# Performance work log

Measured on AMD Instinct MI355X. Metric: run time of the kernel, lower is better.

The kernel has to match this reference:

```python
"""Two layers of a hybrid streaming encoder with parallel head groups (Hymba-style), run for two request groups with the same weights.

Each layer: h = h + W_out( concat[ mixer_A(xn), mixer_B(xn) ] ), where xn = RMSNorm(h) and one combined input projection W_in feeds both mixers.
  mixer A (short gated convolution, 1024 channels): y_A = B * conv3_causal(C * X) * silu(Z_A)
  mixer B (gated DeltaNet, 8 heads x 128): causal conv4 + SiLU on q/k/v, L2-normalised q/k, beta = sigmoid(.),
    per-head decay g = -exp(A_log) * softplus(a + dt_bias); S_t = exp(g_t) (I - beta_t k_t k_t^T) S_{t-1} + beta_t k_t v_t^T,
    o_t = S_t^T q_t (exact chunked WY form), then RMSNorm(o) * w * silu(Z_B).
16 learned meta tokens are prepended to each new stream (group i) and dropped from the output; final RMSNorm.

Inputs:
  x_prompt       (BATCH, SEQ, D_MODEL)          first frames of new streams (positions 0..SEQ-1)
  x_sample       (DEC_BATCH, DEC_SEQ, D_MODEL)  next frames of running streams (positions PAST_LEN..)
  state_conv_a   (DEPTH, DEC_BATCH, 2, 1024)    last 2 conv-input rows (C*X) of mixer A
  state_conv_qkv (DEPTH, DEC_BATCH, 3, 3072)    last 3 pre-conv q|k|v rows of mixer B
  state_delta    (DEPTH, DEC_BATCH, 8, 128, 128) gated-delta state S (key dim x value dim)
  weights: meta_tokens (16, D), norm_w (DEPTH, D), w_in (DEPTH, D, 8208), conv_a_w (DEPTH, 3, 1024),
    conv_qkv_w (DEPTH, 4, 3072), a_log (DEPTH, 8), dt_bias (DEPTH, 8), o_norm_w (DEPTH, 128),
    w_out (DEPTH, 2048, D), final_norm_w (D,)
Output tuple:
  (y_prompt (BATCH, SEQ, D_MODEL), y_sample (DEC_BATCH, DEC_SEQ, D_MODEL),
   prompt_conv_a (DEPTH, BATCH, 2, 1024), prompt_conv_qkv (DEPTH, BATCH, 3, 3072), prompt_delta (DEPTH, BATCH, 8, 128, 128),
   sample_conv_a (DEPTH, DEC_BATCH, 2, 1024), sample_conv_qkv (DEPTH, DEC_BATCH, 3, 3072), sample_delta (DEPTH, DEC_BATCH, 8, 128, 128))
"""
import math
import jax, jax.numpy as jnp
from jax import lax
import numpy as np

D_MODEL = 2048
BATCH = 4
SEQ = 8192
DEPTH = 2
DEC_BATCH = 8
DEC_SEQ = 64

CHUNK = 64
N_META = 16
D_CONV_BR = 1024
CONV_A_W = 3
N_HEADS = 8
HEAD_DIM = 128
D_DELTA = N_HEADS * HEAD_DIM
D_QKV = 3 * D_DELTA
CONV_QKV_W = 4
D_MIX = D_CONV_BR + D_DELTA
PROJ_SIZES = (D_CONV_BR, D_CONV_BR, D_CONV_BR, D_CONV_BR, D_QKV, D_DELTA, N_HEADS, N_HEADS)
D_PROJ = sum(PROJ_SIZES)
PROJ_CUTS = [int(c) for c in np.cumsum(PROJ_SIZES)[:-1]]
EPS = 1e-6


def _rmsnorm(x, w):
    xf = x.astype(jnp.float32)
    y = xf * lax.rsqrt(jnp.mean(xf * xf, axis=-1, keepdims=True) + EPS) * w.astype(jnp.float32)
    return y.astype(x.dtype)


def _l2norm(x):
    return x * lax.rsqrt(jnp.sum(x * x, axis=-1, keepdims=True) + EPS)


def _causal_conv(u_full, w):
    width = w.shape[0]
    l = u_full.shape[1] - width + 1
    out = u_full[:, 0:l] * w[0]
    for j in range(1, width):
        out = out + u_full[:, j:j + l] * w[j]
    return out


def _gdn_chunked(q, k, v, g, beta, s0, chunk):
    """Exact gated delta rule in chunked WY form.
    q, k: (B, L, H, DK) (q pre-scaled), v: (B, L, H, DV), g, beta: (B, L, H), s0: (B, H, DK, DV); L % chunk == 0.
    Returns final state (B, H, DK, DV) and outputs (B, L, H, DV)."""
    b, l, h, _ = q.shape
    n = l // chunk

    def blk(t):
        t = t.reshape((b, n, chunk, h) + t.shape[3:])
        return jnp.moveaxis(t, (1, 3), (0, 2))

    qc, kc, vc, bc = blk(q), blk(k), blk(v), blk(beta)
    gc = jnp.cumsum(blk(g), axis=-1)
    idx = jnp.arange(chunk)
    causal = idx[:, None] >= idx[None, :]
    strict = idx[:, None] > idx[None, :]
    decay = jnp.exp(jnp.where(causal, gc[..., :, None] - gc[..., None, :], -jnp.inf))
    kk = jnp.einsum('nbhid,nbhjd->nbhij', kc * bc[..., None], kc) * decay
    eye = jnp.eye(chunk, dtype=kk.dtype)
    a_mat = jnp.where(strict, kk, 0.0) + eye
    t_mat = lax.linalg.triangular_solve(a_mat, jnp.broadcast_to(eye, a_mat.shape),
                                        left_side=True, lower=True, unit_diagonal=True)
    u = jnp.einsum('nbhij,nbhjd->nbhid', t_mat, vc * bc[..., None])
    w = jnp.einsum('nbhij,nbhjd->nbhid', t_mat, kc * (bc * jnp.exp(gc))[..., None])
    qk = jnp.einsum('nbhid,nbhjd->nbhij', qc, kc) * decay

    def step(s, inp):
        q_i, k_i, u_i, w_i, g_i, qk_i = inp
        v_new = u_i - jnp.einsum('bhcd,bhde->bhce', w_i, s)
        o = (jnp.einsum('bhcd,bhde->bhce', q_i * jnp.exp(g_i)[..., None], s)
             + jnp.einsum('bhij,bhje->bhie', qk_i, v_new))
        g_last = g_i[..., -1]
        s = (s * jnp.exp(g_last)[..., None, None]
             + jnp.einsum('bhcd,bhce->bhde', k_i * jnp.exp(g_last[..., None] - g_i)[..., None], v_new))
        return s, o

    s_fin, o = lax.scan(step, s0, (qc, kc, u, w, gc, qk))
    o = jnp.moveaxis(o, (0, 2), (1, 3)).reshape(b, l, h, v.shape[-1])
    return s_fin, o


def _layer(h, conv_a_prev, conv_qkv_prev, s_prev, n_meta,
           norm_w, w_in, conv_a_w, conv_qkv_w, a_log, dt_bias, o_norm_w, w_out):
    dt = h.dtype
    f32 = jnp.float32
    b, l, _ = h.shape
    xn = _rmsnorm(h, norm_w)
    proj = jnp.einsum('bld,dp->blp', xn, w_in)
    a_b, a_c, a_x, a_z, qkv, z_b, b_logit, a_logit = jnp.split(proj, PROJ_CUTS, axis=-1)

    u_full = jnp.concatenate([conv_a_prev.astype(dt), a_c * a_x], axis=1)
    y_a = a_b * _causal_conv(u_full, conv_a_w) * jax.nn.silu(a_z)
    new_conv_a = u_full[:, -(CONV_A_W - 1):]

    qkv_full = jnp.concatenate([conv_qkv_prev.astype(dt), qkv], axis=1)
    new_conv_qkv = qkv_full[:, -(CONV_QKV_W - 1):]
    qkv_c = jax.nn.silu(_causal_conv(qkv_full, conv_qkv_w)).astype(f32)
    q, k, v = jnp.split(qkv_c, 3, axis=-1)
    q = _l2norm(q.reshape(b, l, N_HEADS, HEAD_DIM)) * (HEAD_DIM ** -0.5)
    k = _l2norm(k.reshape(b, l, N_HEADS, HEAD_DIM))
    v = v.reshape(b, l, N_HEADS, HEAD_DIM)
    beta = jax.nn.sigmoid(b_logit.astype(f32))
    g = -jnp.exp(a_log.astype(f32)) * jax.nn.softplus(a_logit.astype(f32) + dt_bias.astype(f32))
    s = s_prev.astype(f32)
    if n_meta > 0:
        s, o_meta = _gdn_chunked(q[:, :n_meta], k[:, :n_meta], v[:, :n_meta],
                                 g[:, :n_meta], beta[:, :n_meta], s, n_meta)
        s, o_rest = _gdn_chunked(q[:, n_meta:], k[:, n_meta:], v[:, n_meta:],
                                 g[:, n_meta:], beta[:, n_meta:], s, CHUNK)
        o = jnp.concatenate([o_meta, o_rest], axis=1)
    else:
        s, o = _gdn_chunked(q, k, v, g, beta, s, min(l, CHUNK))
    o = _rmsnorm(o, o_norm_w) * jax.nn.silu(z_b.astype(f32).reshape(b, l, N_HEADS, HEAD_DIM))
    y_b = o.reshape(b, l, D_DELTA).astype(dt)

    y = jnp.einsum('blm,md->bld', jnp.concatenate([y_a, y_b], axis=-1), w_out)
    return h + y, new_conv_a, new_conv_qkv, s.astype(dt)


def setup_inputs(seed: int = 0) -> dict:
    key = jax.random.key(seed)
    ks = jax.random.split(key, 16)
    f32 = jnp.float32
    nrm = jax.random.normal
    x_prompt = nrm(ks[0], (BATCH, SEQ, D_MODEL), f32)
    x_sample = nrm(ks[1], (DEC_BATCH, DEC_SEQ, D_MODEL), f32)
    state_conv_a = nrm(ks[2], (DEPTH, DEC_BATCH, CONV_A_W - 1, D_CONV_BR), f32)
    state_conv_qkv = nrm(ks[3], (DEPTH, DEC_BATCH, CONV_QKV_W - 1, D_QKV), f32)
    state_delta = 0.1 * nrm(ks[4], (DEPTH, DEC_BATCH, N_HEADS, HEAD_DIM, HEAD_DIM), f32)
    meta_tokens = nrm(ks[5], (N_META, D_MODEL), f32)
    norm_w = 1.0 + 0.02 * nrm(ks[6], (DEPTH, D_MODEL), f32)
    w_in = nrm(ks[7], (DEPTH, D_MODEL, D_PROJ), f32) * (D_MODEL ** -0.5)
    conv_a_w = nrm(ks[8], (DEPTH, CONV_A_W, D_CONV_BR), f32) * (CONV_A_W ** -0.5)
    conv_qkv_w = nrm(ks[9], (DEPTH, CONV_QKV_W, D_QKV), f32) * (CONV_QKV_W ** -0.5)
    a_log = jnp.log(jax.random.uniform(ks[10], (DEPTH, N_HEADS), f32, 1.0, 16.0))
    dt0 = jnp.exp(jax.random.uniform(ks[11], (DEPTH, N_HEADS), f32, math.log(1e-3), math.log(1e-1)))
    dt_bias = dt0 + jnp.log(-jnp.expm1(-dt0))
    o_norm_w = 1.0 + 0.02 * nrm(ks[12], (DEPTH, HEAD_DIM), f32)
    w_out = nrm(ks[13], (DEPTH, D_MIX, D_MODEL), f32) * (D_MIX ** -0.5)
    final_norm_w = 1.0 + 0.02 * nrm(ks[14], (D_MODEL,), f32)
    return {"x_prompt": x_prompt, "x_sample": x_sample,
            "state_conv_a": state_conv_a, "state_conv_qkv": state_conv_qkv, "state_delta": state_delta,
            "meta_tokens": meta_tokens, "norm_w": norm_w, "w_in": w_in, "conv_a_w": conv_a_w,
            "conv_qkv_w": conv_qkv_w, "a_log": a_log, "dt_bias": dt_bias, "o_norm_w": o_norm_w,
            "w_out": w_out, "final_norm_w": final_norm_w}


def reference(x_prompt, x_sample, state_conv_a, state_conv_qkv, state_delta,
              meta_tokens, norm_w, w_in, conv_a_w, conv_qkv_w, a_log, dt_bias, o_norm_w,
              w_out, final_norm_w):
    dt = x_prompt.dtype
    b = x_prompt.shape[0]
    meta = jnp.broadcast_to(meta_tokens.astype(dt)[None], (b, N_META, D_MODEL))
    hp = jnp.concatenate([meta, x_prompt], axis=1)
    hs = x_sample
    zero_a = jnp.zeros((b, CONV_A_W - 1, D_CONV_BR), dt)
    zero_qkv = jnp.zeros((b, CONV_QKV_W - 1, D_QKV), dt)
    zero_s = jnp.zeros((b, N_HEADS, HEAD_DIM, HEAD_DIM), jnp.float32)
    p_a, p_qkv, p_s, s_a, s_qkv, s_s = [], [], [], [], [], []
    for layer in range(DEPTH):
        wts = (norm_w[layer], w_in[layer], conv_a_w[layer], conv_qkv_w[layer],
               a_log[layer], dt_bias[layer], o_norm_w[layer], w_out[layer])
        hp, ca, cq, st = _layer(hp, zero_a, zero_qkv, zero_s, N_META, *wts)
        p_a.append(ca); p_qkv.append(cq); p_s.append(st)
        hs, ca, cq, st = _layer(hs, state_conv_a[layer], state_conv_qkv[layer], state_delta[layer], 0, *wts)
        s_a.append(ca); s_qkv.append(cq); s_s.append(st)
    y_prompt = _rmsnorm(hp[:, N_META:], final_norm_w)
    y_sample = _rmsnorm(hs, final_norm_w)
    return (y_prompt, y_sample, jnp.stack(p_a), jnp.stack(p_qkv), jnp.stack(p_s),
            jnp.stack(s_a), jnp.stack(s_qkv), jnp.stack(s_s))
```

## Files before the change

kernel.hip:

```cpp
#include <hip/hip_runtime.h>
#include <hip/hip_bf16.h>
#include <hip/hip_cooperative_groups.h>
#include <cstdio>
namespace cg = cooperative_groups;

typedef unsigned short u16;
using bf16x8 = __attribute__((ext_vector_type(8))) short;
using f32x4 = __attribute__((ext_vector_type(4))) float;

constexpr int DM = 2048;
constexpr int NP = 8208;
constexpr int NPP = 8448;
constexpr int TP = 8208;
constexpr int ROWS_P = 4 * TP;
constexpr int ROWS = ROWS_P + 512;
constexpr int ROWSP = 33536;
constexpr int NCHUNK = 524;
constexpr int NITEM = NCHUNK * 8;
constexpr float EPS = 1e-6f;

constexpr long OFF_WTIN = 0;
constexpr long OFF_WTOUT = OFF_WTIN + 2L * NPP * DM * 2;
constexpr long OFF_HB = OFF_WTOUT + 2L * DM * DM * 2;
constexpr long OFF_PROJ = OFF_HB + (long)ROWSP * DM * 2;
constexpr long OFF_YMIX = OFF_PROJ + (long)ROWS * NP * 2;
constexpr long OFF_SUMSQ = OFF_YMIX + (long)ROWSP * DM * 2;
constexpr long OFF_EGL = OFF_SUMSQ + 3L * ROWSP * 4;
constexpr long OFF_QK = OFF_EGL + 16896;
constexpr long OFF_UT = OFF_QK + (long)NITEM * 4096 * 2;
constexpr long OFF_BAR = OFF_UT + (long)NITEM * 8192 * 2;
constexpr long WS_END = OFF_BAR + 16384;
constexpr long OOFF_W = 0;
constexpr long OOFF_QG = OOFF_W + (long)NITEM * 8192 * 2;
constexpr long OOFF_KPT = OOFF_QG + (long)NITEM * 8192 * 2;
constexpr long YS_OFF = 67108864L;
constexpr long PCA_OFF = YS_OFF + 1048576L;
constexpr long PCQ_OFF = PCA_OFF + 16384L;
constexpr long PD_OFF = PCQ_OFF + 73728L;
constexpr long SCA_OFF = PD_OFF + 1048576L;
constexpr long SCQ_OFF = SCA_OFF + 32768L;
constexpr long SD_OFF = SCQ_OFF + 147456L;

struct Params {
  const float *xp, *xs, *sca, *scq, *sdel, *meta, *normw, *win, *cvaw, *cvqw, *alog, *dtb, *onw, *wout, *fnw;
  float* out;
  unsigned char* ws;
};

typedef __bf16 bf16x2_t __attribute__((ext_vector_type(2)));
typedef float f32x2_t __attribute__((ext_vector_type(2)));
__device__ __forceinline__ unsigned pack2(float a, float b) {
#if defined(__HIP_DEVICE_COMPILE__)
  f32x2_t v = {a, b};
  return __builtin_bit_cast(unsigned, __builtin_convertvector(v, bf16x2_t));
#else
  return 0u;
#endif
}
__device__ __forceinline__ u16 f2bf(float f) { return (u16)(pack2(f, 0.f) & 0xffffu); }
__device__ __forceinline__ int opaque_tid() { int t; asm volatile("v_mov_b32 %0, %1" : "=v"(t) : "v"((int)threadIdx.x)); return t; }
__device__ __forceinline__ float bf2f(u16 h) { return __uint_as_float(((unsigned)h) << 16); }
__device__ __forceinline__ uint2 pack4(float a, float b, float c, float d) { return make_uint2(pack2(a, b), pack2(c, d)); }
__device__ __forceinline__ void unpack4(uint2 v, float* o) {
  o[0] = __uint_as_float(v.x << 16); o[1] = __uint_as_float(v.x & 0xffff0000u);
  o[2] = __uint_as_float(v.y << 16); o[3] = __uint_as_float(v.y & 0xffff0000u);
}
__device__ __forceinline__ void unpack8(uint4 v, float* o) {
  o[0] = __uint_as_float(v.x << 16); o[1] = __uint_as_float(v.x & 0xffff0000u);
  o[2] = __uint_as_float(v.y << 16); o[3] = __uint_as_float(v.y & 0xffff0000u);
  o[4] = __uint_as_float(v.z << 16); o[5] = __uint_as_float(v.z & 0xffff0000u);
  o[6] = __uint_as_float(v.w << 16); o[7] = __uint_as_float(v.w & 0xffff0000u);
}
__device__ __forceinline__ float silu_f(float x) { return x * __frcp_rn(1.f + __expf(-x)); }
__device__ __forceinline__ f32x4 mfma16(bf16x8 a, bf16x8 b, f32x4 c) {
  return __builtin_amdgcn_mfma_f32_16x16x32_bf16(a, b, c, 0, 0, 0);
}
__device__ __forceinline__ bf16x8 ldfrag(const u16* base, int stride, int row, int k) {
  return *reinterpret_cast<const bf16x8*>(base + row * stride + k);
}

__device__ __forceinline__ void l2_touch(const void* ptr) {
  (void)ptr;
}
__device__ __forceinline__ unsigned touch_ld(const void* ptr) { return *reinterpret_cast<const unsigned*>(ptr); }
__device__ __forceinline__ void touch_use(unsigned& acc, unsigned v) { asm volatile("v_add_u32 %0, %0, %1" : "+v"(acc) : "v"(v)); }

__device__ __forceinline__ f32x4 mm16(const float* X, int xr, int xc, const float* Y, int yr, int yc, int kn, int fr, int fq) {
  f32x4 c = {0.f, 0.f, 0.f, 0.f};
  for (int k0 = 0; k0 < kn; k0 += 4) {
    const float a = X[(xr + fr) * 68 + xc + k0 + fq];
    const float b = Y[(yr + k0 + fq) * 68 + yc + fr];
    c = __builtin_amdgcn_mfma_f32_16x16x4f32(a, b, c, 0, 0, 0);
  }
  return c;
}

__device__ __forceinline__ void transpose_tiles(const float* __restrict__ src, u16* __restrict__ dst, const float* __restrict__ scale,
                                                int nsrc, int ntile_n, unsigned char* smem, int widx, int wcnt) {
  float* tile = (float*)smem;
  const int tid = opaque_tid();
  const int ntiles = 32 * ntile_n;
  for (int t = widx; t < ntiles; t += wcnt) {
    const int kt = t & 31, nt = t >> 5;
    const int k0 = kt * 64, n0 = nt * 64;
    {
      const int nl = tid & 63, kb = tid >> 6;
#pragma unroll
      for (int it = 0; it < 8; ++it) {
        const int kl = kb + it * 8;
        const int n = n0 + nl;
        float v = 0.f;
        if (n < nsrc) v = src[(long)(k0 + kl) * nsrc + n] * (scale ? scale[k0 + kl] : 1.f);
        tile[kl * 65 + nl] = v;
      }
    }
    __syncthreads();
    {
      const int nl = tid >> 3, kg = tid & 7;
      float v[8];
#pragma unroll
      for (int e = 0; e < 8; ++e) v[e] = tile[(kg * 8 + e) * 65 + nl];
      uint4 o;
      o.x = pack2(v[0], v[1]); o.y = pack2(v[2], v[3]); o.z = pack2(v[4], v[5]); o.w = pack2(v[6], v[7]);
      *reinterpret_cast<uint4*>(dst + (long)(n0 + nl) * DM + k0 + kg * 8) = o;
    }
    __syncthreads();
  }
}

__device__ __forceinline__ void phase_prep(const Params& p, unsigned char* smem) {
  const int tid = opaque_tid(), wv = tid >> 6, lane = tid & 63;
  u16* hb = (u16*)(p.ws + OFF_HB);
  float* sumsq = (float*)(p.ws + OFF_SUMSQ);
  for (int r = blockIdx.x * 8 + wv; r < ROWSP; r += gridDim.x * 8) {
    const float* src = nullptr;
    if (r < ROWS_P) {
      const int b = r / TP, t = r - b * TP;
      src = (t < 16) ? (p.meta + (long)t * DM) : (p.xp + ((long)b * 8192 + (t - 16)) * DM);
    } else if (r < ROWS) {
      src = p.xs + (long)(r - ROWS_P) * DM;
    }
    float ss = 0.f;
#pragma unroll
    for (int i = 0; i < 8; ++i) {
      const int c = (i * 64 + lane) * 4;
      float4 v = make_float4(0.f, 0.f, 0.f, 0.f);
      if (src) v = *reinterpret_cast<const float4*>(src + c);
      ss += v.x * v.x + v.y * v.y + v.z * v.z + v.w * v.w;
      *reinterpret_cast<uint2*>(hb + (long)r * DM + c) = pack4(v.x, v.y, v.z, v.w);
    }
#pragma unroll
    for (int o = 32; o > 0; o >>= 1) ss += __shfl_xor(ss, o);
    if (lane == 0) sumsq[r] = ss;
  }
  for (long i = (long)blockIdx.x * 512 + tid; i < 2L * ROWSP; i += (long)gridDim.x * 512) sumsq[ROWSP + i] = 0.f;
  transpose_tiles(p.win, (u16*)(p.ws + OFF_WTIN), p.normw, NP, NPP / 64, smem, blockIdx.x, gridDim.x);
  transpose_tiles(p.wout, (u16*)(p.ws + OFF_WTOUT), nullptr, DM, DM / 64, smem, blockIdx.x, gridDim.x);
}

constexpr int BM = 256, BK = 64, HALF = 128, HT = HALF * BK;

__device__ __forceinline__ int lds_byte(int r, int c) {
  int st = (r >> 4) * 2 + (c >> 5), rr = r & 15, cc = c & 31, ob = rr * 64 + cc * 2;
  return st * 1024 + (ob ^ (((ob >> 9) & 1) << 5));
}
__device__ __forceinline__ void stage_rc(int b, int& R, int& C) {
  int st = b / 1024, sb = b % 1024, swz = sb ^ (((sb >> 9) & 1) << 5);
  R = (st >> 1) * 16 + swz / 64; C = (st & 1) * 32 + (swz % 64) / 2;
}

template <int EPI>
__device__ __forceinline__ void gemm_phase(const Params& p, int layer, unsigned char* smem) {
  typedef __hip_bfloat16 bf16;
  bf16* shm = (bf16*)smem;
  const bf16* A = (const bf16*)(p.ws + (EPI == 1 ? OFF_HB : OFF_YMIX));
  const bf16* Bt = (EPI == 1) ? (const bf16*)(p.ws + OFF_WTIN) + (long)layer * NPP * DM
                              : (const bf16*)(p.ws + OFF_WTOUT) + (long)layer * DM * DM;
  constexpr int K = DM;
  constexpr int nM = ROWSP / BM;
  constexpr int nN = (EPI == 1) ? NPP / BM : DM / BM;
  constexpr int WGM = 4;
  constexpr int nwg = nM * nN;
#define SA(b, h) (shm + ((b) * 2 + (h)) * HT)
#define SB(b, h) (shm + (4 + (b) * 2 + (h)) * HT)
#define OA(b, h) ((((b) * 2 + (h)) * HT) * 2)
#define OB(b, h) (((4 + (b) * 2 + (h)) * HT) * 2)
#define STAGE(PO, BASE, br, kt) do { const char* _ub = (const char*)(BASE) + ((long)(br) * K + (long)(kt) * BK) * 2; \
      asm volatile("s_add_u32 m0, %0, %3\n\ts_nop 0\n\tglobal_load_lds_dwordx4 %1, %2" :: "s"(ldsw), "v"(soff0), "s"(_ub), "n"(PO) : "memory", "scc"); \
      asm volatile("s_add_u32 m0, %0, %3\n\ts_nop 0\n\tglobal_load_lds_dwordx4 %1, %2" :: "s"(ldsw), "v"(soff1), "s"(_ub), "n"((PO) + 8192) : "memory", "scc"); } while (0)
#define LDA(dst, b, h) for (int m = 0; m < 4; ++m) for (int k = 0; k < 2; ++k) \
    dst[m][k] = *reinterpret_cast<const bf16x8*>((char*)SA(b, h) + lds_byte(wr * 64 + m * 16 + fr, k * 32 + fq * 8))
#define LDB(dst, b, h) for (int n = 0; n < 2; ++n) for (int k = 0; k < 2; ++k) \
    dst[n][k] = *reinterpret_cast<const bf16x8*>((char*)SB(b, h) + lds_byte(wc * 32 + n * 16 + fr, k * 32 + fq * 8))
#define MMA(ai, bj, At, Bt_) do { __builtin_amdgcn_s_setprio(1); \
    for (int m = 0; m < 4; ++m) for (int n = 0; n < 2; ++n) for (int k = 0; k < 2; ++k) \
      acc[ai][bj][m][n] = __builtin_amdgcn_mfma_f32_16x16x32_bf16(At[m][k], Bt_[n][k], acc[ai][bj][m][n], 0, 0, 0); \
    __builtin_amdgcn_s_setprio(0); } while (0)
#define WAIT_V(n) asm volatile("s_waitcnt vmcnt(" #n ")" ::: "memory")
#define WAIT_L(n) asm volatile("s_waitcnt lgkmcnt(" #n ")" ::: "memory")
#define BAR __builtin_amdgcn_s_barrier()
#define SCHED __builtin_amdgcn_sched_barrier(0)

  const int gtid = opaque_tid() & 511;
  const int wid = __builtin_amdgcn_readfirstlane(gtid >> 6), lane = gtid & 63, wr = wid >> 2, wc = wid & 3, fr = lane & 15, fq = lane >> 4;
  unsigned soff0, soff1;
  { int _r, _c; stage_rc(gtid * 16, _r, _c); soff0 = (unsigned)(_r * K + _c) * 2u;
    stage_rc(gtid * 16 + 8192, _r, _c); soff1 = (unsigned)(_r * K + _c) * 2u; }
  const unsigned ldsw = (unsigned)(size_t)((__attribute__((address_space(3))) unsigned char*)smem) + (unsigned)wid * 1024u;
  int gdim = (int)gridDim.x;
  asm volatile("" : "+s"(gdim));
  int vb = blockIdx.x;
  if ((gdim & 7) == 0) vb = (blockIdx.x & 7) * (gdim >> 3) + (blockIdx.x >> 3);
  constexpr int nig = WGM * nN;
#define TILE_RC(wg, BR, BC) do { const int gid_ = (wg) / nig, fm_ = gid_ * WGM, gsz_ = min(nM - fm_, WGM); \
    BC = (fm_ + (((wg) % nig) % gsz_)) * BM; BR = (((wg) % nig) / gsz_) * BM; } while (0)
  int brow = 0, bcol = 0;
  if (vb < nwg) {
    TILE_RC(vb, brow, bcol);
    STAGE(OB(0, 0), A, bcol, 0); STAGE(OA(0, 0), Bt, brow, 0);
    STAGE(OB(0, 1), A, bcol + HALF, 0); STAGE(OA(0, 1), Bt, brow + HALF, 0);
  }
  for (int wgid = vb; wgid < nwg; wgid += gdim) {
    f32x4 acc[2][2][4][2] = {};
    bf16x8 At[4][2], B0[2][2], B1[2][2];
    constexpr int nt = K / BK;
    if (wr == 1) BAR;
    WAIT_V(4); BAR;
    STAGE(OB(1, 0), A, bcol, 1); STAGE(OA(1, 0), Bt, brow, 1); STAGE(OB(1, 1), A, bcol + HALF, 1);
    WAIT_V(6); BAR;
    for (int t = 0; t < nt - 2; t += 2) {
      LDB(B0, 0, 0); SCHED; LDA(At, 0, 0); STAGE(OA(1, 1), Bt, brow + HALF, t + 1);
      WAIT_L(8); BAR; WAIT_L(0); MMA(0, 0, At, B0); BAR; SCHED;
      LDB(B1, 0, 1); STAGE(OB(0, 0), A, bcol, t + 2);
      BAR; WAIT_L(0); MMA(0, 1, At, B1); BAR;
      LDA(At, 0, 1); STAGE(OA(0, 0), Bt, brow, t + 2);
      BAR; WAIT_L(0); MMA(1, 0, At, B0); BAR; SCHED;
      STAGE(OB(0, 1), A, bcol + HALF, t + 2);
      WAIT_V(6); BAR; MMA(1, 1, At, B1); BAR;
      LDB(B0, 1, 0); SCHED; LDA(At, 1, 0); STAGE(OA(0, 1), Bt, brow + HALF, t + 2);
      WAIT_L(8); BAR; WAIT_L(0); MMA(0, 0, At, B0); BAR; SCHED;
      LDB(B1, 1, 1); STAGE(OB(1, 0), A, bcol, t + 3);
      BAR; WAIT_L(0); MMA(0, 1, At, B1); BAR;
      LDA(At, 1, 1); STAGE(OA(1, 0), Bt, brow, t + 3);
      BAR; WAIT_L(0); MMA(1, 0, At, B0); BAR; SCHED;
      STAGE(OB(1, 1), A, bcol + HALF, t + 3);
      WAIT_V(6); BAR; MMA(1, 1, At, B1); BAR;
    }
    { LDB(B0, 0, 0); LDA(At, 0, 0); STAGE(OA(1, 1), Bt, brow + HALF, nt - 1);
      BAR; WAIT_L(0); MMA(0, 0, At, B0); BAR;
      LDB(B1, 0, 1); BAR; WAIT_L(0); MMA(0, 1, At, B1); BAR;
      LDA(At, 0, 1); WAIT_V(4); BAR; WAIT_L(0); MMA(1, 0, At, B0); MMA(1, 1, At, B1); BAR; }
    { LDB(B0, 1, 0); LDA(At, 1, 0); WAIT_V(2); BAR; WAIT_L(0); MMA(0, 0, At, B0); BAR;
      LDB(B1, 1, 1); WAIT_V(0); BAR; WAIT_L(0); MMA(0, 1, At, B1); BAR;
      LDA(At, 1, 1); BAR; WAIT_L(0); MMA(1, 0, At, B0); MMA(1, 1, At, B1); BAR; }
    if (wr == 0) BAR;
    const int erow = brow, ecol = bcol;
    if (wgid + gdim < nwg) {
      TILE_RC(wgid + gdim, brow, bcol);
      STAGE(OB(0, 0), A, bcol, 0); STAGE(OA(0, 0), Bt, brow, 0);
      STAGE(OB(0, 1), A, bcol + HALF, 0); STAGE(OA(0, 1), Bt, brow + HALF, 0);
    }
    if (EPI == 1) {
      u16* proj = (u16*)(p.ws + OFF_PROJ);
      const float* sumsq = (const float*)(p.ws + OFF_SUMSQ) + (long)layer * ROWSP;
#pragma unroll
      for (int bj = 0; bj < 2; ++bj)
#pragma unroll
        for (int n = 0; n < 2; ++n) {
          const int tok = ecol + bj * HALF + wc * 32 + n * 16 + fr;
          if (tok < ROWS) {
            const float rs = rsqrtf(sumsq[tok] * (1.f / DM) + EPS);
            u16* prow = proj + (long)tok * NP;
#pragma unroll
            for (int ai = 0; ai < 2; ++ai)
#pragma unroll
              for (int m = 0; m < 4; ++m) {
                const int n0 = erow + ai * HALF + wr * 64 + m * 16 + fq * 4;
                if (n0 < NP)
                  *reinterpret_cast<uint2*>(prow + n0) = pack4(acc[ai][bj][m][n][0] * rs, acc[ai][bj][m][n][1] * rs,
                                                                acc[ai][bj][m][n][2] * rs, acc[ai][bj][m][n][3] * rs);
              }
          }
        }
    } else {
      u16* hb = (u16*)(p.ws + OFF_HB);
      float* sumsq = (float*)(p.ws + OFF_SUMSQ) + (long)(EPI == 2 ? 1 : 2) * ROWSP;
#pragma unroll
      for (int bj = 0; bj < 2; ++bj)
#pragma unroll
        for (int n = 0; n < 2; ++n) {
          const int tok = ecol + bj * HALF + wc * 32 + n * 16 + fr;
          float* dst = nullptr;
          if (EPI == 3) {
            if (tok < ROWS_P) {
              const int b = tok / TP, t = tok - b * TP;
              if (t >= 16) dst = p.out + ((long)b * 8192 + (t - 16)) * DM;
            } else if (tok < ROWS) {
              dst = p.out + YS_OFF + (long)(tok - ROWS_P) * DM;
            }
          }
          u16* hrow = hb + (long)tok * DM;
          float rsum = 0.f;
#pragma unroll
          for (int ai = 0; ai < 2; ++ai)
#pragma unroll
            for (int m = 0; m < 4; ++m) {
              const int n0 = erow + ai * HALF + wr * 64 + m * 16 + fq * 4;
              float r4[4];
              unpack4(*reinterpret_cast<const uint2*>(hrow + n0), r4);
              float v[4];
#pragma unroll
              for (int j = 0; j < 4; ++j) { v[j] = acc[ai][bj][m][n][j] + r4[j]; rsum += v[j] * v[j]; }
              if (EPI == 2) *reinterpret_cast<uint2*>(hrow + n0) = pack4(v[0], v[1], v[2], v[3]);
              else if (dst) *reinterpret_cast<float4*>(dst + n0) = make_float4(v[0], v[1], v[2], v[3]);
            }
          rsum += __shfl_xor(rsum, 16); rsum += __shfl_xor(rsum, 32);
          if (fq == 0) atomicAdd(&sumsq[tok], rsum);
        }
    }
  }
  __syncthreads();
  if (EPI == 2) {
    const int rem = nwg % gdim;
    const int widx = (vb >= rem) ? vb - rem : -1, wcnt = gdim - rem;
    if (wcnt <= 0) {
      transpose_tiles(p.win + (long)DM * NP, (u16*)(p.ws + OFF_WTIN) + (long)NPP * DM, p.normw + DM, NP, NPP / 64, smem, vb, gdim);
      transpose_tiles(p.wout + (long)DM * DM, (u16*)(p.ws + OFF_WTOUT) + (long)DM * DM, nullptr, DM, DM / 64, smem, vb, gdim);
    } else if (widx >= 0) {
      transpose_tiles(p.win + (long)DM * NP, (u16*)(p.ws + OFF_WTIN) + (long)NPP * DM, p.normw + DM, NP, NPP / 64, smem, widx, wcnt);
      transpose_tiles(p.wout + (long)DM * DM, (u16*)(p.ws + OFF_WTOUT) + (long)DM * DM, nullptr, DM, DM / 64, smem, widx, wcnt);
    }
  }
#undef TILE_RC
#undef SA
#undef SB
#undef OA
#undef OB
#undef STAGE
#undef LDA
#undef LDB
#undef MMA
}

#define XB_TMO      128
#define XB_XCNT(j)  (256  + 64 * (j))
#define XB_XSUB(j)  (1280 + 64 * (j))
#define XB_XGEN(j)  (2304 + 64 * (j))
#define XB_TOP      3328
#define XB_TOPGEN   3392
#define XCD_BAR_WORDS 3456
#define XB_SPIN_CAP (1u << 18)
#define LAS __attribute__((address_space(3)))
__device__ __forceinline__ unsigned xb_ld(unsigned* p)              { return __hip_atomic_load(p, __ATOMIC_RELAXED, __HIP_MEMORY_SCOPE_AGENT); }
__device__ __forceinline__ unsigned xb_add(unsigned* p, unsigned v) { return __hip_atomic_fetch_add(p, v, __ATOMIC_RELAXED, __HIP_MEMORY_SCOPE_AGENT); }
__device__ __forceinline__ unsigned xb_xcc_id() { return (unsigned)__builtin_amdgcn_s_getreg((3 << 11) | 20) & 0xFu; }
#define XB_SPIN(cond, bar) do { unsigned _sp = 0; while (cond) { __builtin_amdgcn_s_sleep(1); \
    if ((++_sp & 255u) == 0u) { if (xb_ld(&(bar)[XB_TMO])) break; if (_sp > XB_SPIN_CAP) { atomicAdd(&(bar)[XB_TMO], 1u); break; } } } } while (0)
struct XcdBarrier { unsigned* bar; unsigned x; volatile LAS unsigned* st; };
__device__ __forceinline__ XcdBarrier xcd_barrier_post(unsigned* bar, volatile LAS unsigned* st) {
  XcdBarrier b; b.bar = bar; b.x = xb_xcc_id(); b.st = st;
  if (threadIdx.x == 0) (void)xb_add(&bar[XB_XCNT(b.x)], 1u);
  return b;
}
__device__ __forceinline__ void xcd_barrier_complete(unsigned* bar, unsigned x, unsigned& nloc, unsigned& nx) {
  const unsigned G = gridDim.x * gridDim.y * gridDim.z;
  unsigned sum, cnt, mine, sp = 0u;
  for (;;) {
    sum = 0u; cnt = 0u; mine = 0u;
#pragma unroll
    for (unsigned j = 0; j < 16; ++j) { const unsigned c = xb_ld(&bar[XB_XCNT(j)]); sum += c; cnt += (c > 0u) ? 1u : 0u; mine = (j == x) ? c : mine; }
    if (sum == G) break;
    __builtin_amdgcn_s_sleep(1);
    if ((++sp & 255u) == 0u) { if (xb_ld(&bar[XB_TMO])) break; if (sp > XB_SPIN_CAP) { atomicAdd(&bar[XB_TMO], 1u); break; } }
  }
  nloc = mine > 0u ? mine : 1u; nx = cnt > 0u ? cnt : 1u;
}
__device__ __forceinline__ void xcd_barrier(const XcdBarrier& b) {
  asm volatile("s_waitcnt vmcnt(0)" ::: "memory");
  __syncthreads();
  if (threadIdx.x == 0) {
    unsigned* bar = b.bar;
    __builtin_amdgcn_s_waitcnt(0);
    unsigned nloc = b.st[0], nx = b.st[1];
    if (nloc == 0u) { xcd_barrier_complete(bar, b.x, nloc, nx); b.st[0] = nloc; b.st[1] = nx; }
    const unsigned old = xb_add(&bar[XB_XSUB(b.x)], 1u);
    const unsigned gen = old / nloc;
    if (old + 1u == (gen + 1u) * nloc) {
      __builtin_amdgcn_fence(__ATOMIC_RELEASE, "agent");
      asm volatile("s_waitcnt vmcnt(0)" ::: "memory");
      const unsigned og = xb_add(&bar[XB_TOP], 1u);
      const unsigned tg = og / nx;
      if (og + 1u == (tg + 1u) * nx) xb_add(&bar[XB_TOPGEN], 1u);
      else XB_SPIN(xb_ld(&bar[XB_TOPGEN]) == tg, bar);
      __builtin_amdgcn_fence(__ATOMIC_ACQUIRE, "agent");
      xb_add(&bar[XB_XGEN(b.x)], 1u);
      asm volatile("s_waitcnt vmcnt(0)" ::: "memory");
    } else {
      XB_SPIN(xb_ld(&bar[XB_XGEN(b.x)]) == gen, bar);
      __builtin_amdgcn_fence(__ATOMIC_ACQUIRE, "agent");
      asm volatile("s_waitcnt vmcnt(0)" ::: "memory");
    }
  }
  __syncthreads();
}

__device__ __forceinline__ void chunk_geom(int cid, int& row0, int& nvalid, int& prevmode, int& sidx, bool& lastc) {
  if (cid < 516) {
    const int s = cid / 129, c = cid - s * 129;
    sidx = s; lastc = (c == 128);
    if (c == 0) { row0 = s * TP; nvalid = 16; prevmode = 0; }
    else { row0 = s * TP + 16 + (c - 1) * 64; nvalid = 64; prevmode = 1; }
  } else {
    sidx = cid - 516; row0 = ROWS_P + sidx * 64; nvalid = 64; prevmode = 2; lastc = true;
  }
}

__device__ __forceinline__ long item_slot(int cid, int h) {
  if (cid < 516) { const int s = cid / 129, c = cid - s * 129; return (long)((s * 8 + h) * 129 + c); }
  return (long)(4128 + (cid - 516) * 8 + h);
}

__device__ __forceinline__ void chunk_prep(const Params& p, int layer, int item, int nitem, unsigned char* smem) {
  const int tid = opaque_tid() & 511, wv = __builtin_amdgcn_readfirstlane(tid >> 6), lane = tid & 63, fr = lane & 15, fq = lane >> 4;
  const int cid = item >> 3, h = item & 7;
  int row0, nvalid, prevmode, sidx; bool lastc;
  chunk_geom(cid, row0, nvalid, prevmode, sidx, lastc);
  u16* sKB = (u16*)smem;
  u16* sK = sKB + 64 * 136;
  u16* sQ = sK + 64 * 136;
  u16* sVBT = sQ + 64 * 136;
  u16* sKBGT = sVBT + 128 * 72;
  u16* sT = sKBGT + 128 * 72;
  float* sA = (float*)(sT + 64 * 72);
  float* sBeta = sA + 64 * 68;
  float* sGc = sBeta + 64;
  u16* sKPT = (u16*)(sGc + 64);
  float* sTf = (float*)smem;
  float* sY = sTf + 64 * 68;
  int zoff;
  asm volatile("v_mov_b32 %0, 0" : "=v"(zoff));
  const u16* proj = (const u16*)(p.ws + OFF_PROJ);
  const long slot = item_slot(cid, h);
  u16* Wd = (u16*)((unsigned char*)p.out) + slot * 24576;
  u16* QG = Wd + 8192;
  u16* KPT = Wd + 16384;
  u16* UTd = (u16*)(p.ws + OFF_QK) + slot * 12288;
  u16* QKd = UTd + 8192;
  float* EGL = (float*)(p.ws + OFF_EGL);

  unsigned tch = 0;
  {
    if (nitem >= 0) {
      int nrow0, nnv, npm, nsi; bool nl;
      chunk_geom(nitem >> 3, nrow0, nnv, npm, nsi, nl);
      const int nh = nitem & 7;
      if (tid < 402) {
        const int r = tid / 6, m6 = tid - r * 6;
        tch = touch_ld(proj + (long)(nrow0 - 3 + r) * NP + 4096 + (m6 >> 1) * 1024 + nh * 128 + (m6 & 1) * 64);
      } else if (tid >= 448) {
        tch = touch_ld(proj + (long)(nrow0 + (tid - 448)) * NP + 8192 + nh);
      }
    }
  }
  if (wv == 0) {
    float beta = 0.f, g = 0.f;
    if (lane < nvalid) {
      const long rb = (long)(row0 + lane) * NP;
      const float bl = bf2f(proj[rb + 8192 + h]);
      const float al = bf2f(proj[rb + 8200 + h]) + p.dtb[layer * 8 + h];
      beta = 1.f / (1.f + expf(-bl));
      const float sp = (al > 20.f) ? al : log1pf(expf(al));
      g = -expf(p.alog[layer * 8 + h]) * sp;
    }
    float gc = g;
#pragma unroll
    for (int o = 1; o < 64; o <<= 1) { const float t = __shfl_up(gc, o); if (lane >= o) gc += t; }
    sBeta[lane] = beta; sGc[lane] = gc;
  }

  const int rg = tid >> 5, cg = tid & 31, i0 = rg * 4, d0 = cg * 4;
  float qv[4][4], kv[4][4], vv[4][4];
#pragma unroll
  for (int mat = 0; mat < 3; ++mat) {
// ... 212 lines not shown
      *reinterpret_cast<uint2*>(UTd + (((dvb * 4 + ib) * 64 + lane) << 2)) = pack4(c[0], c[1], c[2], c[3]);
    }
#pragma unroll
    for (int ib2 = 0; ib2 < 4; ++ib2) {
      f32x4 c = {0.f, 0.f, 0.f, 0.f};
#pragma unroll
      for (int kk = 0; kk < 2; ++kk)
        c = mfma16(ldfrag(sKBGT, 72, wv * 16 + fr, kk * 32 + fq * 8), ldfrag(sT, 72, ib2 * 16 + fr, kk * 32 + fq * 8), c);
      *reinterpret_cast<uint2*>(Wd + ((((ib2 * 4 + (wv >> 1)) * 64) + ((wv & 1) * 2 + (fq >> 1)) * 16 + fr) << 3) + (fq & 1) * 4) = pack4(c[0], c[1], c[2], c[3]);
    }
  }
  __syncthreads();
  {
    unsigned tacc = 0;
    touch_use(tacc, tch);
    if (tacc == 0x9e3779b9u) ((volatile float*)EGL)[NITEM + 9] = 1.f;
  }
}

__device__ __forceinline__ void gdn_scan(const Params& p, int layer, int widx, unsigned char* smem, const XcdBarrier* xbp, int csplit) {
  const int tid = opaque_tid() & 511, wv = __builtin_amdgcn_readfirstlane(tid >> 6), lane = tid & 63, fr = lane & 15, fq = lane >> 4;
  const bool is_prompt = widx < 128;
  int s, h, sl, nsteps, cid0;
  if (is_prompt) { s = widx >> 5; h = (widx >> 2) & 7; sl = widx & 3; nsteps = 129; cid0 = s * 129; }
  else { const int j = widx - 128; s = j >> 5; h = (j >> 2) & 7; sl = j & 3; nsteps = 1; cid0 = 516 + s; }
  const int dv0 = sl * 32;
  u16* sST = (u16*)smem;
  u16* sVT = sST + 32 * 136;
  u16* sO = sVT + 32 * 72;
  const u16* R1g = (const u16*)((const unsigned char*)p.out);
  const u16* R2g = (const u16*)(p.ws + OFF_QK);
  const float* EGL = (const float*)(p.ws + OFF_EGL);
  const long slot0 = item_slot(cid0, h);
  const int rowbase = is_prompt ? s * TP : ROWS_P + s * 64;
  u16* ymix = (u16*)(p.ws + OFF_YMIX);

  f32x4 accS[2];
#pragma unroll
  for (int nb = 0; nb < 2; ++nb) {
    if (is_prompt) { accS[nb][0] = 0.f; accS[nb][1] = 0.f; accS[nb][2] = 0.f; accS[nb][3] = 0.f; }
    else {
      const float4 v = *reinterpret_cast<const float4*>(p.sdel + ((long)(layer * 8 + s) * 8 + h) * 16384 + (wv * 16 + fr) * 128 + dv0 + nb * 16 + fq * 4);
      accS[nb][0] = v.x; accS[nb][1] = v.y; accS[nb][2] = v.z; accS[nb][3] = v.w;
    }
#pragma unroll
    for (int r = 0; r < 4; ++r) sST[(nb * 16 + fq * 4 + r) * 136 + wv * 16 + fr] = f2bf(accS[nb][r]);
  }
  __syncthreads();
  const int part = wv >> 2;
  const int ib = wv & 3;
  int zoff;
  asm volatile("v_mov_b32 %0, 0" : "=v"(zoff));
#define LDS_BAR() asm volatile("s_waitcnt lgkmcnt(0)\n\ts_barrier" ::: "memory")
#define SCAN_LOAD(IT, F, G, KPF, UU0, UU1, EG) do { \
    const u16* R1p = R1g + (IT) * 24576; const u16* R2p = R2g + (IT) * 12288; \
    _Pragma("unroll") for (int kk = 0; kk < 2; ++kk) \
      KPF[kk] = *reinterpret_cast<const bf16x8*>(R1p + 16384 + (((wv * 2 + kk) * 64 + lane) << 3)); \
    EG = EGL[(IT) + zoff]; \
    { const u16* Fp = R1p + part * 8192;     \
      _Pragma("unroll") for (int kk = 0; kk < 4; ++kk) \
        F[kk] = *reinterpret_cast<const bf16x8*>(Fp + (((ib * 4 + kk) * 64 + lane) << 3)); } \
    if (part == 0) { \
      UU0 = *reinterpret_cast<const uint2*>(R2p + ((((sl * 2) * 4 + ib) * 64 + lane) << 2)); \
      UU1 = *reinterpret_cast<const uint2*>(R2p + ((((sl * 2 + 1) * 4 + ib) * 64 + lane) << 2)); \
    } else { \
      _Pragma("unroll") for (int kk = 0; kk < 2; ++kk) \
        G[kk] = *reinterpret_cast<const bf16x8*>(R2p + 8192 + (((ib * 2 + kk) * 64 + lane) << 3)); } } while (0)
#define SCAN_FLUSH(PROW0, PNV) do { \
    if (tid < 256) { const int i_ = tid >> 2, sg_ = tid & 3; \
      if (i_ < (PNV)) *reinterpret_cast<uint4*>(ymix + (long)((PROW0) + i_) * DM + 1024 + h * 128 + dv0 + sg_ * 8) = \
          *reinterpret_cast<const uint4*>(sO + i_ * 40 + sg_ * 8); } } while (0)
#define SCAN_STEP(STEP, F, G, KPF, UU0, UU1, EGLV, FN, GN, KPFN, UU0N, UU1N, EGLN) do { \
    const int row0 = (is_prompt && (STEP) > 0) ? rowbase + 16 + ((STEP) - 1) * 64 : rowbase; \
    const int nvalid = (is_prompt && (STEP) == 0) ? 16 : 64; \
    { const long itn = slot0 + min((STEP) + 2, nsteps - 1); \
      SCAN_LOAD(itn, FN, GN, KPFN, UU0N, UU1N, EGLN); } \
    if ((STEP) > 0) SCAN_FLUSH(prow0, pnv); \
    f32x4 c0 = {0.f, 0.f, 0.f, 0.f}, c1 = {0.f, 0.f, 0.f, 0.f}; \
    _Pragma("unroll") for (int kk = 0; kk < 4; ++kk) { \
      c0 = mfma16(F[kk], ldfrag(sST, 136, fr, kk * 32 + fq * 8), c0); \
      c1 = mfma16(F[kk], ldfrag(sST, 136, 16 + fr, kk * 32 + fq * 8), c1); } \
    if (part == 0) { \
      float u0[4], u1[4]; \
      unpack4(UU0, u0); unpack4(UU1, u1); \
      *reinterpret_cast<uint2*>(sVT + fr * 72 + ib * 16 + fq * 4) = pack4(u0[0] - c0[0], u0[1] - c0[1], u0[2] - c0[2], u0[3] - c0[3]); \
      *reinterpret_cast<uint2*>(sVT + (16 + fr) * 72 + ib * 16 + fq * 4) = pack4(u1[0] - c1[0], u1[1] - c1[1], u1[2] - c1[2], u1[3] - c1[3]); } \
    LDS_BAR(); \
    _Pragma("unroll") for (int nb = 0; nb < 2; ++nb) { \
      f32x4 c = accS[nb]; \
      c[0] *= EGLV; c[1] *= EGLV; c[2] *= EGLV; c[3] *= EGLV; \
      _Pragma("unroll") for (int kk = 0; kk < 2; ++kk) \
        c = mfma16(ldfrag(sVT, 72, nb * 16 + fr, kk * 32 + fq * 8), KPF[kk], c); \
      accS[nb] = c; \
      _Pragma("unroll") for (int r = 0; r < 4; ++r) sST[(nb * 16 + fq * 4 + r) * 136 + wv * 16 + fr] = f2bf(c[r]); } \
    if (part == 1) { \
      _Pragma("unroll") for (int kk = 0; kk < 2; ++kk) { \
        c0 = mfma16(G[kk], ldfrag(sVT, 72, fr, kk * 32 + fq * 8), c0); \
        c1 = mfma16(G[kk], ldfrag(sVT, 72, 16 + fr, kk * 32 + fq * 8), c1); } \
      _Pragma("unroll") for (int r = 0; r < 4; ++r) { \
        sO[(ib * 16 + fq * 4 + r) * 40 + fr] = f2bf(c0[r]); \
        sO[(ib * 16 + fq * 4 + r) * 40 + 16 + fr] = f2bf(c1[r]); } } \
    LDS_BAR(); \
    prow0 = row0; pnv = nvalid; } while (0)
  bf16x8 fA[4], gA[2], kpfA[2]; uint2 u0A, u1A; float eglA;
  bf16x8 fB[4], gB[2], kpfB[2]; uint2 u0B, u1B; float eglB;
  bf16x8 fC[4], gC[2], kpfC[2]; uint2 u0C, u1C; float eglC;
  int prow0 = 0, pnv = 0;
  SCAN_LOAD(slot0, fA, gA, kpfA, u0A, u1A, eglA);
  SCAN_LOAD(slot0 + min(1, nsteps - 1), fB, gB, kpfB, u0B, u1B, eglB);
  for (int step = 0; step < nsteps; step += 3) {
    if (xbp && step == csplit) xcd_barrier(*xbp);
    SCAN_STEP(step, fA, gA, kpfA, u0A, u1A, eglA, fC, gC, kpfC, u0C, u1C, eglC);
    if (step + 1 < nsteps) SCAN_STEP(step + 1, fB, gB, kpfB, u0B, u1B, eglB, fA, gA, kpfA, u0A, u1A, eglA);
    if (step + 2 < nsteps) SCAN_STEP(step + 2, fC, gC, kpfC, u0C, u1C, eglC, fB, gB, kpfB, u0B, u1B, eglB);
  }
  SCAN_FLUSH(prow0, pnv);
#undef SCAN_STEP
#undef SCAN_FLUSH
#undef SCAN_LOAD
  float* dst = p.out + (is_prompt ? PD_OFF + ((long)(layer * 4 + s) * 8 + h) * 16384 : SD_OFF + ((long)(layer * 8 + s) * 8 + h) * 16384);
#pragma unroll
  for (int nb = 0; nb < 2; ++nb)
    *reinterpret_cast<float4*>(dst + (wv * 16 + fr) * 128 + dv0 + nb * 16 + fq * 4) = make_float4(accS[nb][0], accS[nb][1], accS[nb][2], accS[nb][3]);
  __syncthreads();
}

constexpr int NUNIT = 4 * 513 + 32;
__device__ __forceinline__ void mixer_a_group(const Params& p, int layer, int ug) {
  const int tid = opaque_tid() & 511;
  const int uid = ug * 4 + (tid >> 7);
  if (uid >= NUNIT) return;
  const int c0 = (tid & 127) * 8;
  int row0, sidx; bool first, last, samp;
  if (uid < 2052) { sidx = uid / 513; const int k = uid - sidx * 513; row0 = sidx * TP + 16 * k; first = (k == 0); last = (k == 512); samp = false; }
  else { const int v = uid - 2052; sidx = v >> 2; const int k = v & 3; row0 = ROWS_P + sidx * 64 + 16 * k; first = (k == 0); last = (k == 3); samp = true; }
  const u16* proj = (const u16*)(p.ws + OFF_PROJ);
  u16* ymix = (u16*)(p.ws + OFF_YMIX);
  float w0[8], w1[8], w2[8], um2[8], um1[8];
  {
    const float* cw = p.cvaw + (long)layer * 3 * 1024 + c0;
#pragma unroll
    for (int e = 0; e < 8; ++e) { w0[e] = cw[e]; w1[e] = cw[1024 + e]; w2[e] = cw[2048 + e]; }
  }
  if (first) {
    if (samp) {
      const float* st = p.sca + (long)(layer * 8 + sidx) * 2 * 1024 + c0;
#pragma unroll
      for (int e = 0; e < 8; ++e) { um2[e] = st[e]; um1[e] = st[1024 + e]; }
    } else {
#pragma unroll
      for (int e = 0; e < 8; ++e) { um2[e] = 0.f; um1[e] = 0.f; }
    }
  } else {
    float c[8], x[8];
    unpack8(*reinterpret_cast<const uint4*>(proj + (long)(row0 - 2) * NP + 1024 + c0), c);
    unpack8(*reinterpret_cast<const uint4*>(proj + (long)(row0 - 2) * NP + 2048 + c0), x);
#pragma unroll
    for (int e = 0; e < 8; ++e) um2[e] = c[e] * x[e];
    unpack8(*reinterpret_cast<const uint4*>(proj + (long)(row0 - 1) * NP + 1024 + c0), c);
    unpack8(*reinterpret_cast<const uint4*>(proj + (long)(row0 - 1) * NP + 2048 + c0), x);
#pragma unroll
    for (int e = 0; e < 8; ++e) um1[e] = c[e] * x[e];
  }
  for (int t0 = 0; t0 < 16; t0 += 4) {
    uint4 rbv[4], rcv[4], rxv[4], rzv[4];
#pragma unroll
    for (int q = 0; q < 4; ++q) {
      const long rb = (long)(row0 + t0 + q) * NP + c0;
      rbv[q] = *reinterpret_cast<const uint4*>(proj + rb);
      rcv[q] = *reinterpret_cast<const uint4*>(proj + rb + 1024);
      rxv[q] = *reinterpret_cast<const uint4*>(proj + rb + 2048);
      rzv[q] = *reinterpret_cast<const uint4*>(proj + rb + 3072);
    }
#pragma unroll
    for (int q = 0; q < 4; ++q) {
      float b[8], c[8], x[8], z[8], y[8];
      unpack8(rbv[q], b); unpack8(rcv[q], c); unpack8(rxv[q], x); unpack8(rzv[q], z);
#pragma unroll
      for (int e = 0; e < 8; ++e) {
        const float u = c[e] * x[e];
        const float cv = w0[e] * um2[e] + w1[e] * um1[e] + w2[e] * u;
        y[e] = b[e] * cv * silu_f(z[e]);
        um2[e] = um1[e]; um1[e] = u;
      }
      uint4 o;
      o.x = pack2(y[0], y[1]); o.y = pack2(y[2], y[3]); o.z = pack2(y[4], y[5]); o.w = pack2(y[6], y[7]);
      *reinterpret_cast<uint4*>(ymix + (long)(row0 + t0 + q) * DM + c0) = o;
    }
  }
  if (last) {
    float* dst = p.out + (samp ? SCA_OFF + (long)(layer * 8 + sidx) * 2 * 1024 : PCA_OFF + (long)(layer * 4 + sidx) * 2 * 1024) + c0;
#pragma unroll
    for (int e = 0; e < 8; ++e) { dst[e] = um2[e]; dst[1024 + e] = um1[e]; }
  }
}

__device__ __forceinline__ void phase_post(const Params& p, int layer) {
  const int tid = opaque_tid() & 511;
  const u16* proj = (const u16*)(p.ws + OFF_PROJ);
  u16* ymix = (u16*)(p.ws + OFF_YMIX);
  const int hh = (tid >> 4) & 7, d = (tid & 15) * 8;
  float w[8];
#pragma unroll
  for (int e = 0; e < 8; ++e) w[e] = p.onw[layer * 128 + d + e];
  for (int g = blockIdx.x; g < ROWS / 4; g += gridDim.x) {
    const int row = g * 4 + (tid >> 7);
    u16* op = ymix + (long)row * DM + 1024 + hh * 128 + d;
    float o[8], z[8];
    unpack8(*reinterpret_cast<const uint4*>(op), o);
    unpack8(*reinterpret_cast<const uint4*>(proj + (long)row * NP + 7168 + hh * 128 + d), z);
    float ss = 0.f;
#pragma unroll
    for (int e = 0; e < 8; ++e) ss += o[e] * o[e];
    ss += __shfl_xor(ss, 1); ss += __shfl_xor(ss, 2); ss += __shfl_xor(ss, 4); ss += __shfl_xor(ss, 8);
    const float rs = rsqrtf(ss * (1.f / 128.f) + EPS);
    float y[8];
#pragma unroll
    for (int e = 0; e < 8; ++e) y[e] = o[e] * rs * w[e] * silu_f(z[e]);
    uint4 ov;
    ov.x = pack2(y[0], y[1]); ov.y = pack2(y[2], y[3]); ov.z = pack2(y[4], y[5]); ov.w = pack2(y[6], y[7]);
    *reinterpret_cast<uint4*>(op) = ov;
  }
}

__device__ __forceinline__ void phase_final(const Params& p) {
  const int tid = opaque_tid() & 511, wv = tid >> 6, lane = tid & 63;
  const float* sumsq = (const float*)(p.ws + OFF_SUMSQ) + 2L * ROWSP;
  for (int r = blockIdx.x * 8 + wv; r < ROWS; r += gridDim.x * 8) {
    float* dst;
    if (r < ROWS_P) {
      const int b = r / TP, t = r - b * TP;
      if (t < 16) continue;
      dst = p.out + ((long)b * 8192 + (t - 16)) * DM;
    } else {
      dst = p.out + YS_OFF + (long)(r - ROWS_P) * DM;
    }
    const float rs = rsqrtf(sumsq[r] * (1.f / DM) + EPS);
#pragma unroll
    for (int i = 0; i < 8; ++i) {
      const int c = (i * 64 + lane) * 4;
      float4 v = *reinterpret_cast<const float4*>(dst + c);
      const float4 w = *reinterpret_cast<const float4*>(p.fnw + c);
      v.x *= rs * w.x; v.y *= rs * w.y; v.z *= rs * w.z; v.w *= rs * w.w;
      *reinterpret_cast<float4*>(dst + c) = v;
    }
  }
}

typedef const __attribute__((address_space(4))) Params* CParamsPtr;
__device__ __forceinline__ Params ldparams(CParamsPtr q) {
#if defined(__HIP_DEVICE_COMPILE__)
  asm volatile("" : "+s"(q));
  Params r;
  r.xp = q->xp; r.xs = q->xs; r.sca = q->sca; r.scq = q->scq; r.sdel = q->sdel; r.meta = q->meta; r.normw = q->normw; r.win = q->win;
  r.cvaw = q->cvaw; r.cvqw = q->cvqw; r.alog = q->alog; r.dtb = q->dtb; r.onw = q->onw; r.wout = q->wout; r.fnw = q->fnw;
  r.out = q->out; r.ws = q->ws;
  return r;
#else
  return Params{};
#endif
}

__global__ void __launch_bounds__(512) mega(Params p_unused) {
  extern __shared__ __attribute__((aligned(16))) unsigned char smem[];
  cg::grid_group grid = cg::this_grid();
  CParamsPtr kp = (CParamsPtr)__builtin_amdgcn_kernarg_segment_ptr();
  volatile LAS unsigned* xst = (volatile LAS unsigned*)(smem + 147440);
  if (threadIdx.x < 2) xst[threadIdx.x] = 0u;
  __syncthreads();
  XcdBarrier xb;
  { const Params p = ldparams(kp); xb = xcd_barrier_post((unsigned*)(p.ws + OFF_BAR), xst); }
  { const Params p = ldparams(kp); phase_prep(p, smem); }
  grid.sync();
  for (int layer = 0; layer < 2; ++layer) {
    { const Params p = ldparams(kp); gemm_phase<1>(p, layer, smem); }
    xcd_barrier(xb);
    const bool split = gridDim.x >= 256;
    const int cprep = split ? 110 : 129, csplit = 108;
    {
      const Params p = ldparams(kp);
      const int per_s = cprep * 8, na = 4 * per_s + 64;
      for (int idx = blockIdx.x; idx < na; idx += gridDim.x) {
        int it[2];
#pragma unroll
        for (int q = 0; q < 2; ++q) {
          const int ix = idx + q * (int)gridDim.x;
          if (ix >= na) it[q] = -1;
          else if (ix < 4 * per_s) { const int s_ = ix / per_s, r_ = ix - s_ * per_s; it[q] = (s_ * 129 + (r_ >> 3)) * 8 + (r_ & 7); }
          else { const int r_ = ix - 4 * per_s; it[q] = (516 + (r_ >> 3)) * 8 + (r_ & 7); }
        }
        chunk_prep(p, layer, it[0], it[1], smem);
      }
    }
    xcd_barrier(xb);
    {
      const Params p = ldparams(kp);
      const int G = gridDim.x, b = blockIdx.x;
      if (split) {
        if (b < 128) gdn_scan(p, layer, (((b & 7) + 8 * (b >> 5)) << 2) + ((b >> 3) & 3), smem, &xb, csplit);
        else {
          if (b < 256) { gdn_scan(p, layer, b, smem, nullptr, 0); gdn_scan(p, layer, b + 128, smem, nullptr, 0); }
          const int per_b = (129 - cprep) * 8, nb = 4 * per_b, W = G - 128;
          for (int idx = b - 128; idx < nb; idx += W) {
            int it[2];
#pragma unroll
            for (int q = 0; q < 2; ++q) {
              const int ix = idx + q * W;
              if (ix >= nb) it[q] = -1;
              else { const int s_ = ix / per_b, r_ = ix - s_ * per_b; it[q] = (s_ * 129 + cprep + (r_ >> 3)) * 8 + (r_ & 7); }
            }
            chunk_prep(p, layer, it[0], it[1], smem);
          }
          constexpr int UGT = (NUNIT + 3) / 4, UG1 = (UGT * 9) / 20;
          for (int ug = b - 128; ug < UG1; ug += W) mixer_a_group(p, layer, ug);
          xcd_barrier(xb);
          for (int ug = UG1 + b - 128; ug < UGT; ug += W) mixer_a_group(p, layer, ug);
        }
      } else {
        for (int w = b; w < 384; w += G) gdn_scan(p, layer, w, smem, nullptr, 0);
        for (int ug = b; ug < (NUNIT + 3) / 4; ug += G) mixer_a_group(p, layer, ug);
      }
    }
    xcd_barrier(xb);
    { const Params p = ldparams(kp); phase_post(p, layer); }
    xcd_barrier(xb);
    { const Params p = ldparams(kp); if (layer == 0) gemm_phase<2>(p, layer, smem); else gemm_phase<3>(p, layer, smem); }
    xcd_barrier(xb);
  }
  { const Params p = ldparams(kp); phase_final(p); }
}

extern "C" void kernel_launch(void* const* d_in, const int* in_sizes, int n_in,
                              void* d_out, int out_size, void* d_ws, size_t ws_size,
                              hipStream_t stream) {
  constexpr size_t kLds = 147456;
  static int grid_blocks = 0;
// ... 22 lines not shown
```

Baseline: 4.276 ms.

## Permute W_in columns so GEMM epilogue fuses mixer-A gating products

The W_in transpose now interleaves the B, C, X and Z column groups of mixer A so that each 64-wide output tile holds matching channels of all four. The input-projection GEMM epilogue then computes u = C*X and g = B*silu(Z) directly and writes only these two 1024-wide products into the projection buffer. The short-conv phase reads two streams instead of four and skips the elementwise gating it used to do. This cuts projection writes and later reads for mixer A, at the cost of a more complex epilogue and a gather-style read pattern during the weight transpose. The products are rounded to bf16 once, in a different place than before.

```diff
diff --git a/kernel.hip b/kernel.hip
--- a/kernel.hip
+++ b/kernel.hip
@@ -96,7 +96,7 @@
 }
 
 __device__ __forceinline__ void transpose_tiles(const float* __restrict__ src, u16* __restrict__ dst, const float* __restrict__ scale,
-                                                int nsrc, int ntile_n, unsigned char* smem, int widx, int wcnt) {
+                                                int nsrc, int ntile_n, unsigned char* smem, int widx, int wcnt, bool perm) {
   float* tile = (float*)smem;
   const int tid = opaque_tid();
   const int ntiles = 32 * ntile_n;
@@ -108,7 +108,7 @@
 #pragma unroll
       for (int it = 0; it < 8; ++it) {
         const int kl = kb + it * 8;
-        const int n = n0 + nl;
+        const int n = (perm && n0 < 4096) ? ((nl >> 4) * 1024 + (n0 >> 6) * 16 + (nl & 15)) : n0 + nl;
         float v = 0.f;
         if (n < nsrc) v = src[(long)(k0 + kl) * nsrc + n] * (scale ? scale[k0 + kl] : 1.f);
         tile[kl * 65 + nl] = v;
@@ -154,8 +154,8 @@
     if (lane == 0) sumsq[r] = ss;
   }
   for (long i = (long)blockIdx.x * 512 + tid; i < 2L * ROWSP; i += (long)gridDim.x * 512) sumsq[ROWSP + i] = 0.f;
-  transpose_tiles(p.win, (u16*)(p.ws + OFF_WTIN), p.normw, NP, NPP / 64, smem, blockIdx.x, gridDim.x);
-  transpose_tiles(p.wout, (u16*)(p.ws + OFF_WTOUT), nullptr, DM, DM / 64, smem, blockIdx.x, gridDim.x);
+  transpose_tiles(p.win, (u16*)(p.ws + OFF_WTIN), p.normw, NP, NPP / 64, smem, blockIdx.x, gridDim.x, true);
+  transpose_tiles(p.wout, (u16*)(p.ws + OFF_WTOUT), nullptr, DM, DM / 64, smem, blockIdx.x, gridDim.x, false);
 }
 
 constexpr int BM = 256, BK = 64, HALF = 128, HT = HALF * BK;
@@ -271,6 +271,20 @@
           if (tok < ROWS) {
             const float rs = rsqrtf(sumsq[tok] * (1.f / DM) + EPS);
             u16* prow = proj + (long)tok * NP;
+            if (erow < 4096) {
+#pragma unroll
+              for (int ai = 0; ai < 2; ++ai) {
+                const int c0 = ((erow >> 6) + ai * 2 + wr) * 16 + fq * 4;
+                float uu[4], gg[4];
+#pragma unroll
+                for (int j = 0; j < 4; ++j) {
+                  uu[j] = (acc[ai][bj][1][n][j] * rs) * (acc[ai][bj][2][n][j] * rs);
+                  gg[j] = (acc[ai][bj][0][n][j] * rs) * silu_f(acc[ai][bj][3][n][j] * rs);
+                }
+                *reinterpret_cast<uint2*>(prow + 1024 + c0) = pack4(uu[0], uu[1], uu[2], uu[3]);
+                *reinterpret_cast<uint2*>(prow + c0) = pack4(gg[0], gg[1], gg[2], gg[3]);
+              }
+            } else
 #pragma unroll
             for (int ai = 0; ai < 2; ++ai)
 #pragma unroll
@@ -324,11 +338,11 @@
     const int rem = nwg % gdim;
     const int widx = (vb >= rem) ? vb - rem : -1, wcnt = gdim - rem;
     if (wcnt <= 0) {
-      transpose_tiles(p.win + (long)DM * NP, (u16*)(p.ws + OFF_WTIN) + (long)NPP * DM, p.normw + DM, NP, NPP / 64, smem, vb, gdim);
-      transpose_tiles(p.wout + (long)DM * DM, (u16*)(p.ws + OFF_WTOUT) + (long)DM * DM, nullptr, DM, DM / 64, smem, vb, gdim);
+      transpose_tiles(p.win + (long)DM * NP, (u16*)(p.ws + OFF_WTIN) + (long)NPP * DM, p.normw + DM, NP, NPP / 64, smem, vb, gdim, true);
+      transpose_tiles(p.wout + (long)DM * DM, (u16*)(p.ws + OFF_WTOUT) + (long)DM * DM, nullptr, DM, DM / 64, smem, vb, gdim, false);
     } else if (widx >= 0) {
-      transpose_tiles(p.win + (long)DM * NP, (u16*)(p.ws + OFF_WTIN) + (long)NPP * DM, p.normw + DM, NP, NPP / 64, smem, widx, wcnt);
-      transpose_tiles(p.wout + (long)DM * DM, (u16*)(p.ws + OFF_WTOUT) + (long)DM * DM, nullptr, DM, DM / 64, smem, widx, wcnt);
+      transpose_tiles(p.win + (long)DM * NP, (u16*)(p.ws + OFF_WTIN) + (long)NPP * DM, p.normw + DM, NP, NPP / 64, smem, widx, wcnt, true);
+      transpose_tiles(p.wout + (long)DM * DM, (u16*)(p.ws + OFF_WTOUT) + (long)DM * DM, nullptr, DM, DM / 64, smem, widx, wcnt, false);
     }
   }
 #undef TILE_RC
@@ -847,36 +861,25 @@
       for (int e = 0; e < 8; ++e) { um2[e] = 0.f; um1[e] = 0.f; }
     }
   } else {
-    float c[8], x[8];
-    unpack8(*reinterpret_cast<const uint4*>(proj + (long)(row0 - 2) * NP + 1024 + c0), c);
-    unpack8(*reinterpret_cast<const uint4*>(proj + (long)(row0 - 2) * NP + 2048 + c0), x);
-#pragma unroll
-    for (int e = 0; e < 8; ++e) um2[e] = c[e] * x[e];
-    unpack8(*reinterpret_cast<const uint4*>(proj + (long)(row0 - 1) * NP + 1024 + c0), c);
-    unpack8(*reinterpret_cast<const uint4*>(proj + (long)(row0 - 1) * NP + 2048 + c0), x);
-#pragma unroll
-    for (int e = 0; e < 8; ++e) um1[e] = c[e] * x[e];
+    unpack8(*reinterpret_cast<const uint4*>(proj + (long)(row0 - 2) * NP + 1024 + c0), um2);
+    unpack8(*reinterpret_cast<const uint4*>(proj + (long)(row0 - 1) * NP + 1024 + c0), um1);
   }
   for (int t0 = 0; t0 < 16; t0 += 4) {
-    uint4 rbv[4], rcv[4], rxv[4], rzv[4];
+    uint4 rgv[4], ruv[4];
 #pragma unroll
     for (int q = 0; q < 4; ++q) {
       const long rb = (long)(row0 + t0 + q) * NP + c0;
-      rbv[q] = *reinterpret_cast<const uint4*>(proj + rb);
-      rcv[q] = *reinterpret_cast<const uint4*>(proj + rb + 1024);
-      rxv[q] = *reinterpret_cast<const uint4*>(proj + rb + 2048);
-      rzv[q] = *reinterpret_cast<const uint4*>(proj + rb + 3072);
+      rgv[q] = *reinterpret_cast<const uint4*>(proj + rb);
+      ruv[q] = *reinterpret_cast<const uint4*>(proj + rb + 1024);
     }
 #pragma unroll
     for (int q = 0; q < 4; ++q) {
-      float b[8], c[8], x[8], z[8], y[8];
-      unpack8(rbv[q], b); unpack8(rcv[q], c); unpack8(rxv[q], x); unpack8(rzv[q], z);
+      float g[8], u[8], y[8];
+      unpack8(rgv[q], g); unpack8(ruv[q], u);
 #pragma unroll
       for (int e = 0; e < 8; ++e) {
-        const float u = c[e] * x[e];
-        const float cv = w0[e] * um2[e] + w1[e] * um1[e] + w2[e] * u;
-        y[e] = b[e] * cv * silu_f(z[e]);
-        um2[e] = um1[e]; um1[e] = u;
+        y[e] = g[e] * (w0[e] * um2[e] + w1[e] * um1[e] + w2[e] * u[e]);
+        um2[e] = um1[e]; um1[e] = u[e];
       }
       uint4 o;
       o.x = pack2(y[0], y[1]); o.y = pack2(y[2], y[3]); o.z = pack2(y[4], y[5]); o.w = pack2(y[6], y[7]);
```

Result: no change. 4.222 ms (-1.3%).
